# Optimization experiments

Hardware: AMD Instinct MI355X
Metric: run time of the kernel (lower is better)

The kernel has to match this reference:

```python
import jax
import jax.numpy as jnp
from jax import lax

D_MODEL = 1024
BATCH = 16
SEQ = 2048
DEPTH = 4

GRID_W = 64
CTX_LEN = 256
QBLK = 128
ROPE_THETA = 10000.0
EPS = 1e-6
NEG = -1e30
DH = 64
N_BRANCH = 4
BR_WIDTH = 8 * DH
H_A = 8
Q_LORA = 256
KV_LORA = 128
NOPE_A = 64
ROPE_A = 32
V_A = 64
H_B = 8
KV_B = 2
WINDOW = 128
H_C = 8
KH_MAX = 8
KW = 16
H_D = 8
KV_D = 2
D_FF = 256 * (-(-8 * D_MODEL // (3 * 256)))
MOD_CHUNKS = 6

IN_SPLITS = (
    ('a_cq', Q_LORA), ('a_ckv', KV_LORA), ('a_kr', ROPE_A),
    ('b_q', H_B * DH), ('b_k', KV_B * DH), ('b_v', KV_B * DH),
    ('c_q', H_C * DH), ('c_k', H_C * DH), ('c_v', H_C * DH),
    ('d_q', H_D * DH), ('d_k', KV_D * DH), ('d_v', KV_D * DH),
    ('gate', N_BRANCH * D_MODEL),
)
IN_COLS = sum(w for _, w in IN_SPLITS)


def rmsnorm(x, g):
    xf = x.astype(jnp.float32)
    y = xf * lax.rsqrt(jnp.mean(xf * xf, axis=-1, keepdims=True) + EPS)
    return (y * g.astype(jnp.float32)).astype(x.dtype)


def split_cols(p):
    out = {}
    off = 0
    for name, w in IN_SPLITS:
        out[name] = p[..., off:off + w]
        off += w
    return out


def heads(t, h):
    return t.reshape(t.shape[0], t.shape[1], h, t.shape[-1] // h)


def rope_1d(x, pos):
    d = x.shape[-1]
    inv = ROPE_THETA ** (-jnp.arange(d // 2, dtype=jnp.float32) * 2.0 / d)
    ang = pos.astype(jnp.float32)[:, None] * inv[None, :]
    cos = jnp.cos(ang)[:, None, :]
    sin = jnp.sin(ang)[:, None, :]
    xf = x.astype(jnp.float32)
    x1, x2 = xf[..., :d // 2], xf[..., d // 2:]
    return jnp.concatenate([x1 * cos - x2 * sin, x2 * cos + x1 * sin], axis=-1).astype(x.dtype)


def axial_rope(x, rows_pos, cols_pos):
    h = x.shape[-1] // 2
    return jnp.concatenate([rope_1d(x[..., :h], rows_pos), rope_1d(x[..., h:], cols_pos)], axis=-1)


def attend_dense(q, k, v, scale, sink=None):
    B, Tq, Hkv, G, dk = q.shape
    nb = Tq // QBLK
    qb = jnp.moveaxis(q.reshape(B, nb, QBLK, Hkv, G, dk), 1, 0)

    def block(qi):
        s = jnp.einsum('bqhgd,bkhd->bhgqk', qi, k, preferred_element_type=jnp.float32) * scale
        if sink is not None:
            sk = jnp.broadcast_to(sink.astype(jnp.float32)[None, :, :, None, None], s.shape[:-1] + (1,))
            p = jax.nn.softmax(jnp.concatenate([s, sk], axis=-1), axis=-1)[..., :-1]
        else:
            p = jax.nn.softmax(s, axis=-1)
        return jnp.einsum('bhgqk,bkhd->bqhgd', p.astype(v.dtype), v)

    o = lax.map(block, qb)
    return jnp.moveaxis(o, 0, 1).reshape(B, Tq, Hkv * G * v.shape[-1])


def attend_window(q, k, v, ck, cv, sink, scale):
    B, T, Hkv, G, d = q.shape
    L = ck.shape[1]
    nb = T // QBLK
    pad = ((0, 0), (QBLK, QBLK), (0, 0), (0, 0))

    def band(t):
        tp = jnp.pad(t, pad).reshape(B, nb + 2, QBLK, Hkv, t.shape[-1])
        tb = jnp.concatenate([tp[:, :-2], tp[:, 1:-1], tp[:, 2:]], axis=2)
        return jnp.moveaxis(tb, 1, 0)

    kb, vb = band(k), band(v)
    qb = jnp.moveaxis(q.reshape(B, nb, QBLK, Hkv, G, d), 1, 0)
    qi = jnp.arange(QBLK)[:, None] + QBLK
    kj = jnp.arange(3 * QBLK)[None, :]
    near = jnp.abs(qi - kj) <= WINDOW
    nloc = 3 * QBLK

    def block(args):
        n, qn, kn, vn = args
        kabs = n * QBLK - QBLK + kj
        valid = near & (kabs >= 0) & (kabs < T)
        s_loc = jnp.einsum('bqhgd,bkhd->bhgqk', qn, kn, preferred_element_type=jnp.float32) * scale
        s_loc = jnp.where(valid, s_loc, NEG)
        s_ctx = jnp.einsum('bqhgd,bkhd->bhgqk', qn, ck, preferred_element_type=jnp.float32) * scale
        s_snk = jnp.broadcast_to(sink.astype(jnp.float32)[None, :, :, None, None], s_loc.shape[:-1] + (1,))
        p = jax.nn.softmax(jnp.concatenate([s_loc, s_ctx, s_snk], axis=-1), axis=-1)
        p_loc = p[..., :nloc].astype(v.dtype)
        p_ctx = p[..., nloc:nloc + L].astype(v.dtype)
        return jnp.einsum('bhgqk,bkhd->bqhgd', p_loc, vn) + jnp.einsum('bhgqk,bkhd->bqhgd', p_ctx, cv)

    o = lax.map(block, (jnp.arange(nb), qb, kb, vb))
    return jnp.moveaxis(o, 0, 1).reshape(B, T, Hkv * G * d)


def attend_neighbourhood(q, k, v, ck, cv, rpb, scale):
    B, T, H, d = q.shape
    rows = T // GRID_W
    kh = min(KH_MAX, rows)
    nk = kh * GRID_W
    kg = k.reshape(B, rows, GRID_W, H, d)
    vg = v.reshape(B, rows, GRID_W, H, d)
    qg = jnp.moveaxis(q.reshape(B, rows, GRID_W, H, d), 1, 0)
    qc = jnp.arange(GRID_W)
    c0 = jnp.clip(qc - KW // 2, 0, GRID_W - KW)
    kc = jnp.arange(nk) % GRID_W
    kr_off = jnp.arange(nk) // GRID_W
    col_ok = (kc[None, :] >= c0[:, None]) & (kc[None, :] < c0[:, None] + KW)
    dc_idx = jnp.clip(kc[None, :] - qc[:, None], -(KW - 1), KW - 1) + (KW - 1)
    L = ck.shape[1]

    def row(args):
        r, qr = args
        r0 = jnp.clip(r - kh // 2, 0, rows - kh)
        kr = lax.dynamic_slice_in_dim(kg, r0, kh, axis=1).reshape(B, nk, H, d)
        vr = lax.dynamic_slice_in_dim(vg, r0, kh, axis=1).reshape(B, nk, H, d)
        dr_idx = jnp.clip(r0 + kr_off - r, -(KH_MAX - 1), KH_MAX - 1) + (KH_MAX - 1)
        bias = rpb[:, dr_idx[None, :], dc_idx].astype(jnp.float32)
        s_loc = jnp.einsum('bqhd,bkhd->bhqk', qr, kr, preferred_element_type=jnp.float32) * scale + bias
        s_loc = jnp.where(col_ok, s_loc, NEG)
        s_ctx = jnp.einsum('bqhd,bkhd->bhqk', qr, ck, preferred_element_type=jnp.float32) * scale
        p = jax.nn.softmax(jnp.concatenate([s_loc, s_ctx], axis=-1), axis=-1)
        p_loc = p[..., :nk].astype(v.dtype)
        p_ctx = p[..., nk:nk + L].astype(v.dtype)
        return jnp.einsum('bhqk,bkhd->bqhd', p_loc, vr) + jnp.einsum('bhqk,bkhd->bqhd', p_ctx, cv)

    o = lax.map(row, (jnp.arange(rows), qg))
    return jnp.moveaxis(o, 0, 1).reshape(B, T, H * d)


def gated_merge(gate_pre, branches, w_branch, w_out):
    o = jnp.stack(branches, axis=2)
    up = jnp.einsum('btnw,nwd->btnd', o, w_branch)
    g = jax.nn.sigmoid(gate_pre.reshape(up.shape))
    return jnp.sum(g * up, axis=2) @ w_out


def swiglu(u, w1, w2):
    a, b = jnp.split(u @ w1, 2, axis=-1)
    return (jax.nn.silu(a) * b) @ w2


def token_mixers(ux, uc, rows_pos, cols_pos, ctx_out, w_in, g_a_q, g_a_kv, w_a_uq, w_a_ukv,
                 sink_b, rpb_c, g_d_q, g_d_k, w_branch, w_out):
    B, T, _ = ux.shape
    L = uc.shape[1]
    px = split_cols(ux @ w_in)
    pc = split_cols(uc @ w_in)
    rope = lambda t: axial_rope(t, rows_pos, cols_pos)
    g_b = H_B // KV_B
    g_d = H_D // KV_D
    s_a = (NOPE_A + ROPE_A) ** -0.5
    s_h = DH ** -0.5

    def mla_q(p):
        return heads(rmsnorm(p['a_cq'], g_a_q) @ w_a_uq, H_A)

    def mla_kv(p, rotate):
        kv = heads(rmsnorm(p['a_ckv'], g_a_kv) @ w_a_ukv, H_A)
        kr = p['a_kr'][:, :, None, :]
        if rotate:
            kr = rope(kr)
        k = jnp.concatenate([kv[..., :NOPE_A], jnp.broadcast_to(kr, kv.shape[:-1] + (ROPE_A,))], axis=-1)
        return k, kv[..., NOPE_A:]

    qa = mla_q(px)
    qa = jnp.concatenate([qa[..., :NOPE_A], rope(qa[..., NOPE_A:])], axis=-1)
    ka, va = mla_kv(px, True)
    kca, vca = mla_kv(pc, False)
    oa = attend_dense(qa[:, :, :, None], jnp.concatenate([ka, kca], axis=1),
                      jnp.concatenate([va, vca], axis=1), s_a)

    qb = rope(heads(px['b_q'], H_B)).reshape(B, T, KV_B, g_b, DH)
    kb = rope(heads(px['b_k'], KV_B))
    vb = heads(px['b_v'], KV_B)
    kcb = heads(pc['b_k'], KV_B)
    vcb = heads(pc['b_v'], KV_B)
    sink = sink_b.reshape(KV_B, g_b)
    ob = attend_window(qb, kb, vb, kcb, vcb, sink, s_h)

    kcc = heads(pc['c_k'], H_C)
    vcc = heads(pc['c_v'], H_C)
    oc = attend_neighbourhood(heads(px['c_q'], H_C), heads(px['c_k'], H_C), heads(px['c_v'], H_C),
                              kcc, vcc, rpb_c, s_h)

    qd = rope(rmsnorm(heads(px['d_q'], H_D), g_d_q)).reshape(B, T, KV_D, g_d, DH)
    kd = rope(rmsnorm(heads(px['d_k'], KV_D), g_d_k))
    vd = heads(px['d_v'], KV_D)
    kcd = rmsnorm(heads(pc['d_k'], KV_D), g_d_k)
    vcd = heads(pc['d_v'], KV_D)
    od = attend_dense(qd, jnp.concatenate([kd, kcd], axis=1), jnp.concatenate([vd, vcd], axis=1), s_h)

    yx = gated_merge(px['gate'], (oa, ob, oc, od), w_branch, w_out)
    if not ctx_out:
        return yx, None

    oca = attend_dense(mla_q(pc)[:, :, :, None], kca, vca, s_a)
    ocb = attend_dense(heads(pc['b_q'], H_B).reshape(B, L, KV_B, g_b, DH), kcb, vcb, s_h, sink)
    occ = attend_dense(heads(pc['c_q'], H_C)[:, :, :, None], kcc, vcc, s_h)
    ocd = attend_dense(rmsnorm(heads(pc['d_q'], H_D), g_d_q).reshape(B, L, KV_D, g_d, DH), kcd, vcd, s_h)
    yc = gated_merge(pc['gate'], (oca, ocb, occ, ocd), w_branch, w_out)
    return yx, yc


def setup_inputs(seed: int = 0) -> dict:
    key = jax.random.key(seed)
    ks = jax.random.split(key, 23)
    f32 = jnp.float32

    def nrm(k, shape, std):
        return jax.random.normal(k, shape, f32) * std

    def gain(k, n):
        return 1.0 + 0.05 * jax.random.normal(k, (DEPTH, n), f32)

    L = DEPTH
    return {
        'x': nrm(ks[0], (BATCH, SEQ, D_MODEL), 1.0),
        'c': nrm(ks[1], (BATCH, D_MODEL), 1.0),
        'ctx': nrm(ks[2], (BATCH, CTX_LEN, D_MODEL), 1.0),
        'c_ctx': nrm(ks[3], (D_MODEL,), 1.0),
        'w_mod': nrm(ks[4], (L, D_MODEL, MOD_CHUNKS * D_MODEL), 0.5 * D_MODEL ** -0.5),
        'b_mod': nrm(ks[5], (L, MOD_CHUNKS * D_MODEL), 0.02),
        'g_pre_mix': gain(ks[6], D_MODEL),
        'g_post_mix': gain(ks[7], D_MODEL),
        'g_pre_ffn': gain(ks[8], D_MODEL),
        'g_post_ffn': gain(ks[9], D_MODEL),
        'w_in': nrm(ks[10], (L, D_MODEL, IN_COLS), D_MODEL ** -0.5),
        'g_a_q': gain(ks[11], Q_LORA),
        'g_a_kv': gain(ks[12], KV_LORA),
        'w_a_uq': nrm(ks[13], (L, Q_LORA, H_A * (NOPE_A + ROPE_A)), Q_LORA ** -0.5),
        'w_a_ukv': nrm(ks[14], (L, KV_LORA, H_A * (NOPE_A + V_A)), KV_LORA ** -0.5),
        'sink_b': nrm(ks[15], (L, H_B), 0.5),
        'rpb_c': nrm(ks[16], (L, H_C, 2 * KH_MAX - 1, 2 * KW - 1), 0.2),
        'g_d_q': gain(ks[17], DH),
        'g_d_k': gain(ks[18], DH),
        'w_branch': nrm(ks[19], (L, N_BRANCH, BR_WIDTH, D_MODEL), BR_WIDTH ** -0.5),
        'w_out': nrm(ks[20], (L, D_MODEL, D_MODEL), D_MODEL ** -0.5),
        'w_ffn_in': nrm(ks[21], (L, D_MODEL, 2 * D_FF), D_MODEL ** -0.5),
        'w_ffn_out': nrm(ks[22], (L, D_FF, D_MODEL), D_FF ** -0.5),
    }
# ... rest of the reference not shown
```

## Files before the change

kernel.hip:

```cpp
#include <hip/hip_runtime.h>
#include <hip/hip_cooperative_groups.h>
#include <cstdio>
#include <cstdint>
namespace cg = cooperative_groups;

typedef unsigned short bf16_t;
typedef short bf16x8 __attribute__((ext_vector_type(8)));
typedef short bf16x4 __attribute__((ext_vector_type(4)));
typedef float f32x4 __attribute__((ext_vector_type(4)));
typedef float f32x2 __attribute__((ext_vector_type(2)));
typedef unsigned u32x2 __attribute__((ext_vector_type(2)));
typedef unsigned u32x4 __attribute__((ext_vector_type(4)));
#define DEV __device__ __forceinline__

constexpr int DM = 1024, NBATCH = 16, SEQ = 2048, CTX = 256, DEPTH = 4;
constexpr int NCH = 2, BPC = NBATCH / NCH, LAT_C = BPC * SEQ, CTX_C = BPC * CTX, MC = LAT_C + CTX_C, MTOT = MC * NCH;
constexpr int INC = 7584, NPROJ = 3584, NWIN = 7680, PJLD = 2816, DFF = 2816, VTROWS = 1280;
#ifndef REP_G
#define REP_G 1
#endif
#ifndef REP_M
#define REP_M 1
#endif
#ifndef REP_A
#define REP_A 1
#endif
constexpr float LOG2E = 1.4426950408889634f;
constexpr int LST = 72;
constexpr int TILE_E = 128 * LST;
constexpr int SMEM_BYTES = 4 * TILE_E * 2 + 1024;

struct P {
    const float *x, *c, *ctx, *c_ctx, *w_mod, *b_mod, *g_pre_mix, *g_post_mix, *g_pre_ffn, *g_post_ffn, *w_in, *g_a_q, *g_a_kv,
        *w_a_uq, *w_a_ukv, *sink_b, *rpb_c, *g_d_q, *g_d_k, *w_branch, *w_out, *w_ffn_in, *w_ffn_out;
    float* out;
    bf16_t *WinT, *WuqT, *WukvT, *WbrT, *WoutT, *Wf1T, *Wf2T;
    float* mod; f32x2 *rt16, *rt8; float* hc;
    bf16_t *U, *YC, *PJ, *QA, *KN, *VT, *O, *MB, *ACT;
    unsigned char* G;
    unsigned* barw;
};

typedef __bf16 bf16v2 __attribute__((ext_vector_type(2)));
DEV unsigned pk_bf16(float lo, float hi) { bf16v2 v = __builtin_convertvector((f32x2){lo, hi}, bf16v2); return __builtin_bit_cast(unsigned, v); }
DEV float bf2f(unsigned short v) { return __uint_as_float(((unsigned)v) << 16); }
DEV void store4(bf16_t* p, f32x4 v) { u32x2 w; w.x = pk_bf16(v[0], v[1]); w.y = pk_bf16(v[2], v[3]); *(u32x2*)p = w; }
DEV float fexp2(float x) { return __builtin_amdgcn_exp2f(x); }
DEV float frcp(float x) { return __builtin_amdgcn_rcpf(x); }
DEV float wave_sum(float v) {
    v += __shfl_xor(v, 1); v += __shfl_xor(v, 2); v += __shfl_xor(v, 4); v += __shfl_xor(v, 8); v += __shfl_xor(v, 16); v += __shfl_xor(v, 32); return v;
}
DEV int ltid() { int t = threadIdx.x & 255; asm volatile("" : "+v"(t)); return t; }
DEV int uni(int v) { return __builtin_amdgcn_readfirstlane(v); }
DEV float xmax16(float x) { auto r = __builtin_amdgcn_permlane16_swap(__float_as_uint(x), __float_as_uint(x), false, false); return fmaxf(__uint_as_float(r[0]), __uint_as_float(r[1])); }
DEV float xmax32(float x) { auto r = __builtin_amdgcn_permlane32_swap(__float_as_uint(x), __float_as_uint(x), false, false); return fmaxf(__uint_as_float(r[0]), __uint_as_float(r[1])); }
DEV float xadd16(float x) { auto r = __builtin_amdgcn_permlane16_swap(__float_as_uint(x), __float_as_uint(x), false, false); return __uint_as_float(r[0]) + __uint_as_float(r[1]); }
DEV float xadd32(float x) { auto r = __builtin_amdgcn_permlane32_swap(__float_as_uint(x), __float_as_uint(x), false, false); return __uint_as_float(r[0]) + __uint_as_float(r[1]); }
DEV f32x4 mfma16(bf16x8 a, bf16x8 b, f32x4 c) { return __builtin_amdgcn_mfma_f32_16x16x32_bf16(a, b, c, 0, 0, 0); }

template <int NFT, bool SWAP>
DEV void gemm_mainloop(const bf16_t* __restrict__ A, int lda, const bf16_t* __restrict__ Bt, int ldb, int K, f32x4 (&acc)[NFT][4], bf16_t* sm) {
    const int tid = ltid(), lane = tid & 63, wid = uni(tid >> 6), wm = wid & 1, wn = wid >> 1, fr = lane & 15, fq = lane >> 4;
    bf16_t* sA = sm; bf16_t* sB = sm + 2 * TILE_E;
    const int lrow = tid >> 3, lc8 = (tid & 7) * 8;
    const bf16_t* ga = A + (size_t)lrow * lda + lc8;
    const bf16_t* gb = Bt + (size_t)lrow * ldb + lc8;
    u32x4 ra[4], rb[NFT];
#pragma unroll
    for (int ft = 0; ft < NFT; ++ft)
#pragma unroll
        for (int tt = 0; tt < 4; ++tt) acc[ft][tt] = (f32x4){0.f, 0.f, 0.f, 0.f};
#pragma unroll
    for (int i = 0; i < 4; ++i) ra[i] = *(const u32x4*)(ga + (size_t)(i * 32) * lda);
#pragma unroll
    for (int i = 0; i < NFT; ++i) rb[i] = *(const u32x4*)(gb + (size_t)(i * 32) * ldb);
#pragma unroll
    for (int i = 0; i < 4; ++i) *(u32x4*)(sA + (lrow + i * 32) * LST + lc8) = ra[i];
#pragma unroll
    for (int i = 0; i < NFT; ++i) *(u32x4*)(sB + (lrow + i * 32) * LST + lc8) = rb[i];
    const int nk = K >> 6;
    if (nk > 1) {
#pragma unroll
        for (int i = 0; i < 4; ++i) ra[i] = *(const u32x4*)(ga + (size_t)(i * 32) * lda + 64);
#pragma unroll
        for (int i = 0; i < NFT; ++i) rb[i] = *(const u32x4*)(gb + (size_t)(i * 32) * ldb + 64);
    }
    __syncthreads();
    for (int kt = 0; kt < nk; ++kt) {
        const int cur = kt & 1;
        if (kt + 1 < nk) {
            const int nx = cur ^ 1;
#pragma unroll
            for (int i = 0; i < 4; ++i) *(u32x4*)(sA + nx * TILE_E + (lrow + i * 32) * LST + lc8) = ra[i];
#pragma unroll
            for (int i = 0; i < NFT; ++i) *(u32x4*)(sB + nx * TILE_E + (lrow + i * 32) * LST + lc8) = rb[i];
        }
        if (kt + 2 < nk) {
            const int ko = (kt + 2) * 64;
#pragma unroll
            for (int i = 0; i < 4; ++i) ra[i] = *(const u32x4*)(ga + (size_t)(i * 32) * lda + ko);
#pragma unroll
            for (int i = 0; i < NFT; ++i) rb[i] = *(const u32x4*)(gb + (size_t)(i * 32) * ldb + ko);
        }
        __builtin_amdgcn_sched_barrier(0);
        const bf16_t* cA = sA + cur * TILE_E + (wm * 64 + fr) * LST + fq * 8;
        const bf16_t* cB = sB + cur * TILE_E + (wn * NFT * 16 + fr) * LST + fq * 8;
#pragma unroll
        for (int ks = 0; ks < 2; ++ks) {
            bf16x8 af[4], wf[NFT];
#pragma unroll
            for (int tt = 0; tt < 4; ++tt) af[tt] = *(const bf16x8*)(cA + tt * 16 * LST + ks * 32);
#pragma unroll
            for (int ft = 0; ft < NFT; ++ft) wf[ft] = *(const bf16x8*)(cB + ft * 16 * LST + ks * 32);
#pragma unroll
            for (int ft = 0; ft < NFT; ++ft)
#pragma unroll
                for (int tt = 0; tt < 4; ++tt) acc[ft][tt] = SWAP ? mfma16(af[tt], wf[ft], acc[ft][tt]) : mfma16(wf[ft], af[tt], acc[ft][tt]);
        }
        __syncthreads();
    }
}

DEV bool tile_xcd(int q, int x, int nM, int nN, int& m, int& n) {
    const int j = q >> 5, w = q & 31;
    const int pp = (((j >> 1) * 8 + x) << 1) + (j & 1);
    const int npn = nN >> 2;
    if (pp >= (nM >> 3) * npn) return false;
    const int pm = pp / npn, pn = pp - pm * npn;
    m = pm * 8 + (w & 7); n = pn * 4 + (w >> 3);
    return true;
}
#define TILE_LOOP(nM, nN) const int x_ = bid & 7, spx_ = G >> 3; int mt, nt; for (int q_ = bid >> 3; tile_xcd(q_, x_, nM, nN, mt, nt); q_ += spx_)

DEV int srccol(int mapid, int n) {
    switch (mapid) {
    case 0:
        if (n < 2816) { const int rho = n & 255; n = (n & ~255) + ((rho >> 5) & 3) * 64 + (rho >> 7) * 32 + (rho & 31); }
        if (n < 384) return n;
        if (n < 896) return n - 384 + 416;
        if (n < 1024) return n - 896 + 928;
        if (n < 1536) return n - 1024 + 1184;
        if (n < 2048) return n - 1536 + 1696;
        if (n < 2560) return n - 2048 + 2720;
        if (n < 2688) return n - 2560 + 3232;
        if (n < 2720) return n - 2688 + 384;
        if (n < 2816) return -1;
        if (n < 2944) return n - 2816 + 1056;
        if (n < 3456) return n - 2944 + 2208;
        if (n < 3584) return n - 3456 + 3360;
        return n - 3584 + 3488;
    case 1: if (n < 512) return (n >> 6) * 96 + (n & 63); { const int q = n - 512; return (q >> 5) * 96 + 64 + (q & 31); }
    case 2: if (n < 512) return (n >> 6) * 128 + (n & 63); { const int q = n - 512; return (q >> 6) * 128 + 64 + (q & 63); }
    case 4: { const int pn = n >> 8, bj = (n >> 7) & 1, wc = (n >> 5) & 3, s = (n >> 4) & 1, f = n & 15; return s * DFF + pn * 128 + bj * 64 + wc * 16 + f; }
    default: return n;
    }
}
DEV void conv_tile(const float* __restrict__ src, int lds_, int K, bf16_t* __restrict__ dst, int n0, int k0, int mapid, const float* rowscale, float* st) {
    const int tid = ltid();
    {
        const int n = tid & 63, kk = tid >> 6; const int sc_ = srccol(mapid, n0 + n);
#pragma unroll
        for (int i = 0; i < 16; ++i) {
            const int k = kk * 16 + i;
            float v = sc_ >= 0 ? src[(size_t)(k0 + k) * lds_ + sc_] : 0.f;
            if (rowscale) v *= rowscale[k0 + k];
            st[k * 65 + n] = v;
// ... 171 lines not shown
            const u32x4 w = *(const u32x4*)(src + i);
#pragma unroll
            for (int q = 0; q < 4; ++q) { const float a = __uint_as_float(w[q] << 16), b = __uint_as_float(w[q] & 0xffff0000u); ss += a * a + b * b; }
        }
        ss += __shfl_xor(ss, 1);
        if (hf == 0) s_rs[r] = rsqrtf(ss / (float)K + 1e-6f);
    }
    __syncthreads();
    f32x4 acc[4][4];
    const bf16_t* A = p.PJ + (size_t)m0 * PJLD + acol;
    if (isq) {
        const int n0 = j * 128;
        gemm_mainloop<4, false>(A, PJLD, p.WuqT + (size_t)n0 * 256, 256, 256, acc, sm);
        const int slab = n0 + wn * 64; const float qs = 0.10206207261596577f * LOG2E;
#pragma unroll
        for (int tt = 0; tt < 4; ++tt) {
            const int lr = wm * 64 + tt * 16 + fr; const int row = m0 + lr; const float rs = s_rs[lr] * qs;
            const int tok = row & 2047; const int pr = tok >> 6, pc = tok & 63;
            f32x4 v[4] = {acc[0][tt], acc[1][tt], acc[2][tt], acc[3][tt]};
            if (slab >= 512 && lat) {
#pragma unroll
                for (int ft = 0; ft < 4; ++ft) {
                    const int pos = (ft & 1) == 0 ? pr : pc;
#pragma unroll
                    for (int jj = 0; jj < 4; ++jj) {
                        const int i = (fq & 1) * 4 + jj; const f32x2 cs = p.rt8[pos * 8 + i];
                        const float xv = v[ft][jj]; const float o = __shfl_xor(xv, 32);
                        v[ft][jj] = fq < 2 ? xv * cs[0] - o * cs[1] : xv * cs[0] + o * cs[1];
                    }
                }
            }
            bf16_t* dst = p.QA + (size_t)row * 768 + slab + fq * 4;
#pragma unroll
            for (int ft = 0; ft < 4; ++ft) store4(dst + ft * 16, v[ft] * rs);
        }
    } else {
        const int n0 = (j - 6) * 128;
        if (n0 < 512) {
            gemm_mainloop<4, false>(A, PJLD, p.WukvT + (size_t)n0 * 128, 128, 128, acc, sm);
#pragma unroll
            for (int tt = 0; tt < 4; ++tt) {
                const int lr = wm * 64 + tt * 16 + fr; const float rs = s_rs[lr];
                bf16_t* dst = p.KN + (size_t)(m0 + lr) * 512 + n0 + wn * 64 + fq * 4;
#pragma unroll
                for (int ft = 0; ft < 4; ++ft) store4(dst + ft * 16, acc[ft][tt] * rs);
            }
        } else {
            gemm_mainloop<4, true>(A, PJLD, p.WukvT + (size_t)n0 * 128, 128, 128, acc, sm);
            const int vrow0 = 768 + (n0 - 512) + wn * 64;
#pragma unroll
            for (int tt = 0; tt < 4; ++tt) {
                const int lr = wm * 64 + tt * 16 + fq * 4;
                const f32x4 rs = *(const f32x4*)(s_rs + lr);
#pragma unroll
                for (int ft = 0; ft < 4; ++ft) store4(p.VT + (size_t)(vrow0 + ft * 16 + fr) * MC + m0 + lr, acc[ft][tt] * rs);
            }
        }
    }
    __syncthreads();
}

template <int MODE>
DEV void attn_item(const P& p, int layer, int item, bool ctxq, unsigned char* smraw) {
    constexpr bool GQA = (MODE == 1 || MODE == 3);
    constexpr int DQK = (MODE == 0) ? 96 : 64, NKS = DQK / 32, KST = DQK + 8;
    constexpr int KS_E = 64 * 104, VS_E = 64 * 72;
    bf16_t* Ks = (bf16_t*)smraw; bf16_t* Vs = Ks + 2 * KS_E; float* bias_s = (float*)(smraw + (2 * KS_E + 2 * VS_E) * 2);
    const int tid = ltid(), lane = tid & 63, wid = uni(tid >> 6), fr = lane & 15, fq = lane >> 4;
    const int nqt = ctxq ? (GQA ? 8 : 2) : (GQA ? 64 : 16);
    const int nh = GQA ? 2 : 8;
    const int qt = item % nqt, hh = (item / nqt) % nh, lb = item / (nqt * nh);
    const int head = GQA ? hh * 4 + wid : hh;
    const int tok0 = GQA ? qt * 32 : qt * 128 + wid * 32;
    const int qrow0 = (ctxq ? LAT_C + lb * CTX : lb * SEQ) + tok0;
    bf16x8 qf[2][NKS];
#pragma unroll
    for (int q = 0; q < 2; ++q) {
        const int row = qrow0 + q * 16 + fr;
        if (MODE == 0) {
            qf[q][0] = *(const bf16x8*)(p.QA + (size_t)row * 768 + head * 64 + fq * 8);
            qf[q][1] = *(const bf16x8*)(p.QA + (size_t)row * 768 + head * 64 + 32 + fq * 8);
            qf[q][NKS - 1] = *(const bf16x8*)(p.QA + (size_t)row * 768 + 512 + head * 32 + fq * 8);
        } else {
            const int qoff = MODE == 1 ? 384 : (MODE == 2 ? 1024 : 2048);
#pragma unroll
            for (int ks = 0; ks < NKS; ++ks) qf[q][ks] = *(const bf16x8*)(p.PJ + (size_t)row * PJLD + qoff + head * 64 + ks * 32 + fq * 8);
        }
    }
    const int koff = MODE == 1 ? 896 + hh * 64 : (MODE == 2 ? 1536 + hh * 64 : 2560 + hh * 64);
    const int vrow0 = MODE == 0 ? 768 + hh * 64 : (MODE == 1 ? hh * 64 : (MODE == 2 ? 128 + hh * 64 : 640 + hh * 64));
    int ktlo = 0, nlat = 0;
    if (!ctxq) {
        if (MODE == 0 || MODE == 3) { ktlo = 0; nlat = 32; }
        else if (MODE == 1) { const int q0 = qt * 32; const int lo = max(0, q0 - 128), hi = min(SEQ - 1, q0 + 159); ktlo = lo >> 6; nlat = (hi >> 6) - ktlo + 1; }
        else { const int r0a = min(max(2 * qt - 4, 0), 24), r0b = min(max(2 * qt + 1 - 4, 0), 24); ktlo = r0a; nlat = r0b + 8 - r0a; }
    }
    const int nt = 4 + nlat;
    const int ntf = ctxq ? 4 : ((MODE == 0 || MODE == 3) ? 36 : (MODE == 1 ? 9 : 13));
    if (MODE == 2 && !ctxq) { for (int i = tid; i < 465; i += 256) bias_s[i] = p.rpb_c[(layer * 8 + hh) * 465 + i] * LOG2E; }

    u32x4 rk[NKS], rv[2];
    auto tile_krow = [&](int it) { it = min(it, nt - 1); return it < 4 ? LAT_C + lb * CTX + it * 64 : lb * SEQ + (ktlo + it - 4) * 64; };
    auto gload = [&](int it) {
        const int krow = tile_krow(it);
#pragma unroll
        for (int i = 0; i < NKS; ++i) {
            const int id = tid + i * 256;
            if (MODE == 0) {
                const int key = id / 12, c = id - key * 12;
                const bf16_t* src = c < 8 ? p.KN + (size_t)(krow + key) * 512 + hh * 64 + c * 8 : p.PJ + (size_t)(krow + key) * PJLD + 2688 + (c - 8) * 8;
                rk[i] = *(const u32x4*)src;
            } else {
                const int key = id >> 3, c = id & 7;
                rk[i] = *(const u32x4*)(p.PJ + (size_t)(krow + key) * PJLD + koff + c * 8);
            }
        }
#pragma unroll
        for (int i = 0; i < 2; ++i) { const int id = tid + i * 256; const int dv = id >> 3, c = id & 7; rv[i] = *(const u32x4*)(p.VT + (size_t)(vrow0 + dv) * MC + krow + c * 8); }
    };
    auto lstore = [&](int buf) {
#pragma unroll
        for (int i = 0; i < NKS; ++i) {
            const int id = tid + i * 256; int key, c;
            if (MODE == 0) { key = id / 12; c = id - key * 12; } else { key = id >> 3; c = id & 7; }
            *(u32x4*)(Ks + buf * KS_E + key * KST + c * 8) = rk[i];
        }
#pragma unroll
        for (int i = 0; i < 2; ++i) { const int id = tid + i * 256; const int dv = id >> 3, c = id & 7; *(u32x4*)(Vs + buf * VS_E + dv * 72 + c * 8) = rv[i]; }
    };

    f32x4 o[4][2]; float mrun[2], lsum[2];
#pragma unroll
    for (int q = 0; q < 2; ++q) { mrun[q] = -1e30f; lsum[q] = 0.f;
#pragma unroll
        for (int d = 0; d < 4; ++d) o[d][q] = (f32x4){0.f, 0.f, 0.f, 0.f}; }

    gload(0); lstore(0); gload(1); __syncthreads();
    for (int it = 0; it < ntf; ++it) {
        const int cur = it & 1;
        if (it + 1 < ntf) lstore(cur ^ 1);
        if (it + 2 < ntf) gload(it + 2);
        __builtin_amdgcn_sched_barrier(0);
        const int kt = ktlo + it - 4;
        bool active = it < nt;
        int r = 0, r0 = 0;
        if (MODE == 2 && !ctxq && it >= 4) { r = 2 * qt + (wid >> 1); r0 = min(max(r - 4, 0), 24); active = active && (kt >= r0 && kt < r0 + 8); }
        if (active) {
            f32x4 s[4][2];
            const bf16_t* kb = Ks + cur * KS_E + fr * KST + fq * 8;
            bf16x8 kf[4][NKS];
#pragma unroll
            for (int k4 = 0; k4 < 4; ++k4)
#pragma unroll
                for (int ks = 0; ks < NKS; ++ks) kf[k4][ks] = *(const bf16x8*)(kb + k4 * 16 * KST + ks * 32);
            __builtin_amdgcn_sched_barrier(0);
#pragma unroll
            for (int k4 = 0; k4 < 4; ++k4) {
#pragma unroll
                for (int q = 0; q < 2; ++q) s[k4][q] = (f32x4){0.f, 0.f, 0.f, 0.f};
#pragma unroll
                for (int ks = 0; ks < NKS; ++ks)
#pragma unroll
                    for (int q = 0; q < 2; ++q) s[k4][q] = mfma16(kf[k4][ks], qf[q][ks], s[k4][q]);
            }
            const bf16_t* vb = Vs + cur * VS_E + fr * 72 + fq * 4;
            bf16x8 vf[4][2];
#pragma unroll
            for (int d = 0; d < 4; ++d)
#pragma unroll
                for (int kb2 = 0; kb2 < 2; ++kb2) {
                    const u32x2 lo = *(const u32x2*)(vb + d * 16 * 72 + kb2 * 32), hi = *(const u32x2*)(vb + d * 16 * 72 + kb2 * 32 + 16);
                    u32x4 w; w.x = lo.x; w.y = lo.y; w.z = hi.x; w.w = hi.y;
                    vf[d][kb2] = __builtin_bit_cast(bf16x8, w);
                }
            __builtin_amdgcn_sched_barrier(0);
            if (!ctxq && it >= 4) {
                if (MODE == 1) {
#pragma unroll
                    for (int q = 0; q < 2; ++q) {
                        const int qpos = tok0 + q * 16 + fr;
#pragma unroll
                        for (int k4 = 0; k4 < 4; ++k4)
#pragma unroll
                            for (int j = 0; j < 4; ++j) { const int d = qpos - (kt * 64 + k4 * 16 + fq * 4 + j); if (d > 128 || d < -128) s[k4][q][j] = -1e30f; }
                    }
                }
                if (MODE == 2) {
#pragma unroll
                    for (int q = 0; q < 2; ++q) {
                        const int qc = (wid & 1) * 32 + q * 16 + fr; const int c0 = min(max(qc - 8, 0), 48);
                        const int bbase = (kt - r + 7) * 31 + 15 - qc;
#pragma unroll
                        for (int k4 = 0; k4 < 4; ++k4)
#pragma unroll
                            for (int j = 0; j < 4; ++j) {
                                const int kc = k4 * 16 + fq * 4 + j; const bool ok = (kc >= c0 && kc < c0 + 16);
                                const float bv = bias_s[ok ? bbase + kc : 0];
                                s[k4][q][j] = ok ? s[k4][q][j] + bv : -1e30f;
                            }
                    }
                }
            }
            bf16x8 pf[2][2];
#pragma unroll
            for (int q = 0; q < 2; ++q) {
                float mx = -1e30f;
#pragma unroll
                for (int k4 = 0; k4 < 4; ++k4) mx = fmaxf(mx, fmaxf(fmaxf(s[k4][q][0], s[k4][q][1]), fmaxf(s[k4][q][2], s[k4][q][3])));
                mx = xmax32(xmax16(mx));
                const float mnew = fmaxf(mrun[q], mx); const float alpha = fexp2(mrun[q] - mnew); mrun[q] = mnew;
                float ps = 0.f;
#pragma unroll
                for (int k4 = 0; k4 < 4; ++k4)
#pragma unroll
                    for (int j = 0; j < 4; ++j) { const float e = fexp2(s[k4][q][j] - mnew); s[k4][q][j] = e; ps += e; }
                lsum[q] = lsum[q] * alpha + ps;
#pragma unroll
                for (int d = 0; d < 4; ++d) o[d][q] = o[d][q] * alpha;
#pragma unroll
                for (int kb2 = 0; kb2 < 2; ++kb2) {
                    u32x4 w; w.x = pk_bf16(s[2 * kb2][q][0], s[2 * kb2][q][1]); w.y = pk_bf16(s[2 * kb2][q][2], s[2 * kb2][q][3]);
                    w.z = pk_bf16(s[2 * kb2 + 1][q][0], s[2 * kb2 + 1][q][1]); w.w = pk_bf16(s[2 * kb2 + 1][q][2], s[2 * kb2 + 1][q][3]);
                    pf[q][kb2] = __builtin_bit_cast(bf16x8, w);
                }
            }
#pragma unroll
            for (int d = 0; d < 4; ++d)
#pragma unroll
                for (int kb2 = 0; kb2 < 2; ++kb2)
#pragma unroll
                    for (int q = 0; q < 2; ++q) o[d][q] = mfma16(vf[d][kb2], pf[q][kb2], o[d][q]);
        }
        __syncthreads();
    }
#pragma unroll
    for (int q = 0; q < 2; ++q) {
        float l = xadd32(xadd16(lsum[q]));
        if (MODE == 1) l += fexp2(p.sink_b[layer * 8 + head] * LOG2E - mrun[q]);
        const float inv = 1.f / l;
        bf16_t* dst = p.O + (size_t)(qrow0 + q * 16 + fr) * 2048 + MODE * 512 + head * 64 + fq * 4;
#pragma unroll
        for (int d = 0; d < 4; ++d) store4(dst + d * 16, o[d][q] * inv);
    }
}

DEV void merge_tile(const P& p, int ch, int mt, int nt, bf16_t* sm) {
    const int tid_ = ltid(), lane = tid_ & 63, wid = uni(tid_ >> 6), wm = wid & 1, wn = wid >> 1, fr = lane & 15, fq = lane >> 4;
    const int m0 = mt * 128, n0 = nt * 64;
    f32x4 tot[2][4];
#pragma unroll
    for (int ft = 0; ft < 2; ++ft)
#pragma unroll
        for (int tt = 0; tt < 4; ++tt) tot[ft][tt] = (f32x4){0.f, 0.f, 0.f, 0.f};
    for (int n = 0; n < 4; ++n) {
        f32x4 u[2][4];
        gemm_mainloop<2, false>(p.O + (size_t)m0 * 2048 + n * 512, 2048, p.WbrT + ((size_t)n * 1024 + n0) * 512, 512, 512, u, sm);
#pragma unroll
        for (int tt = 0; tt < 4; ++tt) {
            const unsigned char* gp = p.G + (size_t)(m0 + wm * 64 + tt * 16 + fr) * 4096 + n * 1024 + n0 + wn * 32 + fq * 4;
#pragma unroll
            for (int ft = 0; ft < 2; ++ft) {
                const unsigned w = *(const unsigned*)(gp + ft * 16);
                f32x4 g; g[0] = (float)(w & 255u); g[1] = (float)((w >> 8) & 255u); g[2] = (float)((w >> 16) & 255u); g[3] = (float)(w >> 24);
                tot[ft][tt] = tot[ft][tt] + (g * (1.f / 255.f)) * u[ft][tt];
            }
        }
    }
#pragma unroll
    for (int tt = 0; tt < 4; ++tt) {
        bf16_t* dst = p.MB + (size_t)(m0 + wm * 64 + tt * 16 + fr) * 1024 + n0 + wn * 32 + fq * 4;
        store4(dst, tot[0][tt]); store4(dst + 16, tot[1][tt]);
    }
}
DEV void store_tile_T(const f32x4 (&acc)[4][4], bf16_t* base, int ld, int row0, int col0) {
    const int tid_ = ltid(), lane = tid_ & 63, wid = uni(tid_ >> 6), wm = wid & 1, wn = wid >> 1, fr = lane & 15, fq = lane >> 4;
#pragma unroll
    for (int tt = 0; tt < 4; ++tt) {
        bf16_t* dst = base + (size_t)(row0 + wm * 64 + tt * 16 + fr) * ld + col0 + wn * 64 + fq * 4;
#pragma unroll
        for (int ft = 0; ft < 4; ++ft) store4(dst + ft * 16, acc[ft][tt]);
    }
}

namespace pg8 {
#define PG8_LAS __attribute__((address_space(3)))
constexpr int BM = 256, BK = 64, HALF = 128, HTB = HALF * BK * 2  , STAGE_BYTES = 8 * HTB, NXCD = 8, WGM = 8;

__host__ __device__ __forceinline__ int lds_byte(int r, int c) { const int st = (r >> 4) * 2 + (c >> 5), rr = r & 15, cc = c & 31, ob = rr * 64 + cc * 2; return st * 1024 + (ob ^ (((ob >> 9) & 1) << 5)); }
__host__ __device__ __forceinline__ void stage_rc(int b, int& R, int& C) { const int st = b / 1024, sb = b % 1024, swz = sb ^ (((sb >> 9) & 1) << 5); R = (st >> 1) * 16 + swz / 64; C = (st & 1) * 32 + (swz % 64) / 2; }
__host__ __device__ __forceinline__ int perm32(int rho) { const int n = rho >> 4, i = rho & 15; return 8 * (i >> 2) + 4 * n + (i & 3); }

// ... 124 lines not shown
struct XSched {
    int nN, nunits, G, c;
    DEV bool next(int i, pg8::Unit& u) const {
        const int L = i * G + c; if (L >= nunits) return false;
        const int U = ((nunits & 7) == 0 && (G & 7) == 0) ? (L & 7) * (nunits >> 3) + (L >> 3) : L;
        u.pm = U / nN; u.pn = U - u.pm * nN; return true;
    }
    DEV void a_ready(const pg8::Unit&) const {}
    DEV void done(const pg8::Unit&) const {}
};
struct EpiStoreT {
    static constexpr bool PERM = false, AFTER_DRAIN = false;
    bf16_t* out; int ld; int row_off;
    DEV void operator()(const f32x4 (&acc)[2][2][4][2], const pg8::Unit& u, int wr, int wc, int fr, int fq) const {
#pragma unroll
        for (int ai = 0; ai < 2; ++ai)
#pragma unroll
            for (int m = 0; m < 4; ++m) {
                bf16_t* d = out + (size_t)(row_off + u.pm * 256 + ai * 128 + wr * 64 + m * 16 + fr) * ld + u.pn * 256 + wc * 32 + fq * 4;
#pragma unroll
                for (int bj = 0; bj < 2; ++bj)
#pragma unroll
                    for (int n = 0; n < 2; ++n) store4(d + bj * 128 + n * 16, acc[ai][bj][m][n]);
            }
    }
};
struct EpiSwiglu {
    static constexpr bool PERM = false, AFTER_DRAIN = false;
    bf16_t* act;
    DEV void operator()(const f32x4 (&acc)[2][2][4][2], const pg8::Unit& u, int wr, int wc, int fr, int fq) const {
#pragma unroll
        for (int ai = 0; ai < 2; ++ai)
#pragma unroll
            for (int m = 0; m < 4; ++m) {
                bf16_t* d = act + (size_t)(u.pm * 256 + ai * 128 + wr * 64 + m * 16 + fr) * DFF + u.pn * 128 + wc * 16 + fq * 4;
#pragma unroll
                for (int bj = 0; bj < 2; ++bj) {
                    const f32x4 a = acc[ai][bj][m][0], b = acc[ai][bj][m][1]; f32x4 r;
#pragma unroll
                    for (int j = 0; j < 4; ++j) r[j] = a[j] * frcp(1.f + fexp2(-a[j] * LOG2E)) * b[j];
                    store4(d + bj * 64, r);
                }
            }
    }
};
struct EpiVT {
    static constexpr bool PERM = false, AFTER_DRAIN = false;
    bf16_t* vt;
    DEV void operator()(const f32x4 (&acc)[2][2][4][2], const pg8::Unit& u, int wr, int wc, int fr, int fq) const {
#pragma unroll
        for (int bj = 0; bj < 2; ++bj)
#pragma unroll
            for (int n = 0; n < 2; ++n) {
                bf16_t* d = vt + (size_t)(u.pn * 256 + bj * 128 + wc * 32 + n * 16 + fr) * MC + u.pm * 256 + wr * 64 + fq * 4;
#pragma unroll
                for (int ai = 0; ai < 2; ++ai)
#pragma unroll
                    for (int m = 0; m < 4; ++m) store4(d + ai * 128 + m * 16, acc[ai][bj][m][n]);
            }
    }
};
struct EpiGate {
    static constexpr bool PERM = false, AFTER_DRAIN = false;
    unsigned char* g8;
    DEV void operator()(const f32x4 (&acc)[2][2][4][2], const pg8::Unit& u, int wr, int wc, int fr, int fq) const {
#pragma unroll
        for (int ai = 0; ai < 2; ++ai)
#pragma unroll
            for (int m = 0; m < 4; ++m) {
                unsigned char* d = g8 + (size_t)(u.pm * 256 + ai * 128 + wr * 64 + m * 16 + fr) * 4096 + u.pn * 256 + wc * 32 + fq * 4;
#pragma unroll
                for (int bj = 0; bj < 2; ++bj)
#pragma unroll
                    for (int n = 0; n < 2; ++n) {
                        const f32x4 a = acc[ai][bj][m][n]; unsigned w = 0;
#pragma unroll
                        for (int j = 0; j < 4; ++j) { const float s = frcp(1.f + fexp2(-a[j] * LOG2E)); w |= ((unsigned)(s * 255.f + 0.5f)) << (8 * j); }
                        *(unsigned*)(d + bj * 128 + n * 16) = w;
                    }
            }
    }
};
struct EpiGemm1 {
    static constexpr bool PERM = false, AFTER_DRAIN = false;
    const P* pp; int layer;
    DEV void operator()(const f32x4 (&acc)[2][2][4][2], const pg8::Unit& u, int wr, int wc, int fr, int fq) const {
        const int slab = u.pn * 256 + wc * 64; const bool lat = u.pm * 256 < LAT_C;
        if (slab >= 2752) return;
#pragma unroll
        for (int ai = 0; ai < 2; ++ai)
#pragma unroll
            for (int m = 0; m < 4; ++m) {
                f32x4 v[4] = {acc[ai][0][m][0], acc[ai][0][m][1], acc[ai][1][m][0], acc[ai][1][m][1]};
                gemm1_row(v, u.pm * 256 + ai * 128 + wr * 64 + m * 16 + fr, slab, lat, *pp, layer, fq);
            }
    }
};

#define LAS __attribute__((address_space(3)))
#define XB_TMO      128
#define XB_XCNT(j)  (256  + 64 * (j))
#define XB_XSUB(j)  (1280 + 64 * (j))
#define XB_XGEN(j)  (2304 + 64 * (j))
#define XB_TOP      3328
#define XB_TOPGEN   3392
#define XCD_BAR_WORDS 3456
#define XB_SPIN_CAP (1u << 18)

__device__ __forceinline__ unsigned xb_ld(unsigned* p)              { return __hip_atomic_load(p, __ATOMIC_RELAXED, __HIP_MEMORY_SCOPE_AGENT); }
__device__ __forceinline__ unsigned xb_add(unsigned* p, unsigned v) { return __hip_atomic_fetch_add(p, v, __ATOMIC_RELAXED, __HIP_MEMORY_SCOPE_AGENT); }
__device__ __forceinline__ unsigned xb_xcc_id() { return (unsigned)__builtin_amdgcn_s_getreg((3 << 11) | 20) & 0xFu; }
// ... 184 lines not shown
```

Measured before the change: 12.38 ms.

## Swizzle LDS tiles, permute V^T layout, and defer softmax rescaling in attention

Replaces the padded LDS layouts in the GEMM mainloop and the attention K/V staging with XOR-swizzled 128/256-byte rows, aiming to cut bank conflicts and allow single 16-byte V fragment loads. The V^T producers store columns in a permuted order so each lane's eight keys are contiguous. Attention folds the running max into the MFMA accumulator init, rescales only when the new max exceeds the reference by a threshold (ballot-gated), and computes row sums with an extra MFMA against a ones vector instead of cross-lane shuffles. This adds MFMA work and relies on a bounded exponent margin for numerical safety.

```diff
diff --git a/kernel.hip b/kernel.hip
--- a/kernel.hip
+++ b/kernel.hip
@@ -61,8 +61,9 @@
 template <int NFT, bool SWAP>
 DEV void gemm_mainloop(const bf16_t* __restrict__ A, int lda, const bf16_t* __restrict__ Bt, int ldb, int K, f32x4 (&acc)[NFT][4], bf16_t* sm) {
     const int tid = ltid(), lane = tid & 63, wid = uni(tid >> 6), wm = wid & 1, wn = wid >> 1, fr = lane & 15, fq = lane >> 4;
-    bf16_t* sA = sm; bf16_t* sB = sm + 2 * TILE_E;
+    unsigned char* sA = (unsigned char*)sm; unsigned char* sB = sA + 2 * 16384;
     const int lrow = tid >> 3, lc8 = (tid & 7) * 8;
+    const int wofs = lrow * 128 + (((tid & 7) ^ (lrow & 7)) << 4);
     const bf16_t* ga = A + (size_t)lrow * lda + lc8;
     const bf16_t* gb = Bt + (size_t)lrow * ldb + lc8;
     u32x4 ra[4], rb[NFT];
@@ -75,9 +76,9 @@
 #pragma unroll
     for (int i = 0; i < NFT; ++i) rb[i] = *(const u32x4*)(gb + (size_t)(i * 32) * ldb);
 #pragma unroll
-    for (int i = 0; i < 4; ++i) *(u32x4*)(sA + (lrow + i * 32) * LST + lc8) = ra[i];
-#pragma unroll
-    for (int i = 0; i < NFT; ++i) *(u32x4*)(sB + (lrow + i * 32) * LST + lc8) = rb[i];
+    for (int i = 0; i < 4; ++i) *(u32x4*)(sA + wofs + i * 4096) = ra[i];
+#pragma unroll
+    for (int i = 0; i < NFT; ++i) *(u32x4*)(sB + wofs + i * 4096) = rb[i];
     const int nk = K >> 6;
     if (nk > 1) {
 #pragma unroll
@@ -86,14 +87,15 @@
         for (int i = 0; i < NFT; ++i) rb[i] = *(const u32x4*)(gb + (size_t)(i * 32) * ldb + 64);
     }
     __syncthreads();
+    const int rofs0 = ((0 + fq) ^ (fr & 7)) << 4, rofs1 = ((4 + fq) ^ (fr & 7)) << 4;
     for (int kt = 0; kt < nk; ++kt) {
         const int cur = kt & 1;
         if (kt + 1 < nk) {
             const int nx = cur ^ 1;
 #pragma unroll
-            for (int i = 0; i < 4; ++i) *(u32x4*)(sA + nx * TILE_E + (lrow + i * 32) * LST + lc8) = ra[i];
-#pragma unroll
-            for (int i = 0; i < NFT; ++i) *(u32x4*)(sB + nx * TILE_E + (lrow + i * 32) * LST + lc8) = rb[i];
+            for (int i = 0; i < 4; ++i) *(u32x4*)(sA + nx * 16384 + wofs + i * 4096) = ra[i];
+#pragma unroll
+            for (int i = 0; i < NFT; ++i) *(u32x4*)(sB + nx * 16384 + wofs + i * 4096) = rb[i];
         }
         if (kt + 2 < nk) {
             const int ko = (kt + 2) * 64;
@@ -103,15 +105,16 @@
             for (int i = 0; i < NFT; ++i) rb[i] = *(const u32x4*)(gb + (size_t)(i * 32) * ldb + ko);
         }
         __builtin_amdgcn_sched_barrier(0);
-        const bf16_t* cA = sA + cur * TILE_E + (wm * 64 + fr) * LST + fq * 8;
-        const bf16_t* cB = sB + cur * TILE_E + (wn * NFT * 16 + fr) * LST + fq * 8;
+        const unsigned char* cA = sA + cur * 16384 + (wm * 64 + fr) * 128;
+        const unsigned char* cB = sB + cur * 16384 + (wn * NFT * 16 + fr) * 128;
 #pragma unroll
         for (int ks = 0; ks < 2; ++ks) {
+            const int ro = ks ? rofs1 : rofs0;
             bf16x8 af[4], wf[NFT];
 #pragma unroll
-            for (int tt = 0; tt < 4; ++tt) af[tt] = *(const bf16x8*)(cA + tt * 16 * LST + ks * 32);
-#pragma unroll
-            for (int ft = 0; ft < NFT; ++ft) wf[ft] = *(const bf16x8*)(cB + ft * 16 * LST + ks * 32);
+            for (int tt = 0; tt < 4; ++tt) af[tt] = *(const bf16x8*)(cA + tt * 2048 + ro);
+#pragma unroll
+            for (int ft = 0; ft < NFT; ++ft) wf[ft] = *(const bf16x8*)(cB + ft * 2048 + ro);
 #pragma unroll
             for (int ft = 0; ft < NFT; ++ft)
 #pragma unroll
@@ -389,8 +392,9 @@
             for (int tt = 0; tt < 4; ++tt) {
                 const int lr = wm * 64 + tt * 16 + fq * 4;
                 const f32x4 rs = *(const f32x4*)(s_rs + lr);
-#pragma unroll
-                for (int ft = 0; ft < 4; ++ft) store4(p.VT + (size_t)(vrow0 + ft * 16 + fr) * MC + m0 + lr, acc[ft][tt] * rs);
+                const int lp = wm * 64 + (tt >> 1) * 32 + fq * 8 + (tt & 1) * 4;
+#pragma unroll
+                for (int ft = 0; ft < 4; ++ft) store4(p.VT + (size_t)(vrow0 + ft * 16 + fr) * MC + m0 + lp, acc[ft][tt] * rs);
             }
         }
     }
@@ -400,9 +404,10 @@
 template <int MODE>
 DEV void attn_item(const P& p, int layer, int item, bool ctxq, unsigned char* smraw) {
     constexpr bool GQA = (MODE == 1 || MODE == 3);
-    constexpr int DQK = (MODE == 0) ? 96 : 64, NKS = DQK / 32, KST = DQK + 8;
-    constexpr int KS_E = 64 * 104, VS_E = 64 * 72;
-    bf16_t* Ks = (bf16_t*)smraw; bf16_t* Vs = Ks + 2 * KS_E; float* bias_s = (float*)(smraw + (2 * KS_E + 2 * VS_E) * 2);
+    constexpr int DQK = (MODE == 0) ? 96 : 64, NKS = DQK / 32;
+    constexpr int KRB = (MODE == 0) ? 256 : 128, KM = (MODE == 0) ? 15 : 7;
+    constexpr int KT_B = 64 * KRB, VT_B = 64 * 128;
+    unsigned char* Ks = smraw; unsigned char* Vs = smraw + 32768; float* bias_s = (float*)(smraw + 49152);
     const int tid = ltid(), lane = tid & 63, wid = uni(tid >> 6), fr = lane & 15, fq = lane >> 4;
     const int nqt = ctxq ? (GQA ? 8 : 2) : (GQA ? 64 : 16);
     const int nh = GQA ? 2 : 8;
@@ -460,15 +465,16 @@
         for (int i = 0; i < NKS; ++i) {
             const int id = tid + i * 256; int key, c;
             if (MODE == 0) { key = id / 12; c = id - key * 12; } else { key = id >> 3; c = id & 7; }
-            *(u32x4*)(Ks + buf * KS_E + key * KST + c * 8) = rk[i];
-        }
-#pragma unroll
-        for (int i = 0; i < 2; ++i) { const int id = tid + i * 256; const int dv = id >> 3, c = id & 7; *(u32x4*)(Vs + buf * VS_E + dv * 72 + c * 8) = rv[i]; }
+            *(u32x4*)(Ks + buf * KT_B + key * KRB + ((c ^ (key & KM)) << 4)) = rk[i];
+        }
+#pragma unroll
+        for (int i = 0; i < 2; ++i) { const int id = tid + i * 256; const int dv = id >> 3, c = id & 7; *(u32x4*)(Vs + buf * VT_B + dv * 128 + ((c ^ (dv & 7)) << 4)) = rv[i]; }
     };
 
-    f32x4 o[4][2]; float mrun[2], lsum[2];
-#pragma unroll
-    for (int q = 0; q < 2; ++q) { mrun[q] = -1e30f; lsum[q] = 0.f;
+    f32x4 o[4][2], lo[2], negm4[2]; float mref[2];
+    const bf16x8 ones8 = __builtin_bit_cast(bf16x8, (u32x4){0x3F803F80u, 0x3F803F80u, 0x3F803F80u, 0x3F803F80u});
+#pragma unroll
+    for (int q = 0; q < 2; ++q) { mref[q] = 0.f; lo[q] = (f32x4){0.f, 0.f, 0.f, 0.f}; negm4[q] = (f32x4){0.f, 0.f, 0.f, 0.f};
 #pragma unroll
         for (int d = 0; d < 4; ++d) o[d][q] = (f32x4){0.f, 0.f, 0.f, 0.f}; }
 
@@ -484,32 +490,28 @@
         if (MODE == 2 && !ctxq && it >= 4) { r = 2 * qt + (wid >> 1); r0 = min(max(r - 4, 0), 24); active = active && (kt >= r0 && kt < r0 + 8); }
         if (active) {
             f32x4 s[4][2];
-            const bf16_t* kb = Ks + cur * KS_E + fr * KST + fq * 8;
+            const unsigned char* kb = Ks + cur * KT_B + fr * KRB;
             bf16x8 kf[4][NKS];
 #pragma unroll
             for (int k4 = 0; k4 < 4; ++k4)
 #pragma unroll
-                for (int ks = 0; ks < NKS; ++ks) kf[k4][ks] = *(const bf16x8*)(kb + k4 * 16 * KST + ks * 32);
+                for (int ks = 0; ks < NKS; ++ks) kf[k4][ks] = *(const bf16x8*)(kb + k4 * 16 * KRB + (((ks * 4 + fq) ^ (fr & KM)) << 4));
             __builtin_amdgcn_sched_barrier(0);
 #pragma unroll
             for (int k4 = 0; k4 < 4; ++k4) {
 #pragma unroll
-                for (int q = 0; q < 2; ++q) s[k4][q] = (f32x4){0.f, 0.f, 0.f, 0.f};
-#pragma unroll
-                for (int ks = 0; ks < NKS; ++ks)
+                for (int q = 0; q < 2; ++q) s[k4][q] = mfma16(kf[k4][0], qf[q][0], negm4[q]);
+#pragma unroll
+                for (int ks = 1; ks < NKS; ++ks)
 #pragma unroll
                     for (int q = 0; q < 2; ++q) s[k4][q] = mfma16(kf[k4][ks], qf[q][ks], s[k4][q]);
             }
-            const bf16_t* vb = Vs + cur * VS_E + fr * 72 + fq * 4;
+            const unsigned char* vb = Vs + cur * VT_B + fr * 128;
             bf16x8 vf[4][2];
 #pragma unroll
             for (int d = 0; d < 4; ++d)
 #pragma unroll
-                for (int kb2 = 0; kb2 < 2; ++kb2) {
-                    const u32x2 lo = *(const u32x2*)(vb + d * 16 * 72 + kb2 * 32), hi = *(const u32x2*)(vb + d * 16 * 72 + kb2 * 32 + 16);
-                    u32x4 w; w.x = lo.x; w.y = lo.y; w.z = hi.x; w.w = hi.y;
-                    vf[d][kb2] = __builtin_bit_cast(bf16x8, w);
-                }
+                for (int kb2 = 0; kb2 < 2; ++kb2) vf[d][kb2] = *(const bf16x8*)(vb + d * 16 * 128 + (((kb2 * 4 + fq) ^ (fr & 7)) << 4));
             __builtin_amdgcn_sched_barrier(0);
             if (!ctxq && it >= 4) {
                 if (MODE == 1) {
@@ -545,15 +547,21 @@
 #pragma unroll
                 for (int k4 = 0; k4 < 4; ++k4) mx = fmaxf(mx, fmaxf(fmaxf(s[k4][q][0], s[k4][q][1]), fmaxf(s[k4][q][2], s[k4][q][3])));
                 mx = xmax32(xmax16(mx));
-                const float mnew = fmaxf(mrun[q], mx); const float alpha = fexp2(mrun[q] - mnew); mrun[q] = mnew;
-                float ps = 0.f;
+                const bool need = (it == 0) || (mx > 8.f);
+                if (__builtin_amdgcn_ballot_w64(need) != 0ull) {
+                    const float delta = need ? mx : 0.f;
+                    mref[q] += delta; negm4[q] = negm4[q] - delta;
+#pragma unroll
+                    for (int k4 = 0; k4 < 4; ++k4) s[k4][q] = s[k4][q] - delta;
+                    const float alpha = fexp2(-delta);
+                    lo[q] = lo[q] * alpha;
+#pragma unroll
+                    for (int d = 0; d < 4; ++d) o[d][q] = o[d][q] * alpha;
+                }
 #pragma unroll
                 for (int k4 = 0; k4 < 4; ++k4)
 #pragma unroll
-                    for (int j = 0; j < 4; ++j) { const float e = fexp2(s[k4][q][j] - mnew); s[k4][q][j] = e; ps += e; }
-                lsum[q] = lsum[q] * alpha + ps;
-#pragma unroll
-                for (int d = 0; d < 4; ++d) o[d][q] = o[d][q] * alpha;
+                    for (int j = 0; j < 4; ++j) s[k4][q][j] = fexp2(s[k4][q][j]);
 #pragma unroll
                 for (int kb2 = 0; kb2 < 2; ++kb2) {
                     u32x4 w; w.x = pk_bf16(s[2 * kb2][q][0], s[2 * kb2][q][1]); w.y = pk_bf16(s[2 * kb2][q][2], s[2 * kb2][q][3]);
@@ -567,13 +575,17 @@
                 for (int kb2 = 0; kb2 < 2; ++kb2)
 #pragma unroll
                     for (int q = 0; q < 2; ++q) o[d][q] = mfma16(vf[d][kb2], pf[q][kb2], o[d][q]);
+#pragma unroll
+            for (int kb2 = 0; kb2 < 2; ++kb2)
+#pragma unroll
+                for (int q = 0; q < 2; ++q) lo[q] = mfma16(ones8, pf[q][kb2], lo[q]);
         }
         __syncthreads();
     }
 #pragma unroll
     for (int q = 0; q < 2; ++q) {
-        float l = xadd32(xadd16(lsum[q]));
-        if (MODE == 1) l += fexp2(p.sink_b[layer * 8 + head] * LOG2E - mrun[q]);
+        float l = lo[q][0];
+        if (MODE == 1) l += fexp2(p.sink_b[layer * 8 + head] * LOG2E - mref[q]);
         const float inv = 1.f / l;
         bf16_t* dst = p.O + (size_t)(qrow0 + q * 16 + fr) * 2048 + MODE * 512 + head * 64 + fq * 4;
 #pragma unroll
@@ -804,11 +816,11 @@
         for (int bj = 0; bj < 2; ++bj)
 #pragma unroll
             for (int n = 0; n < 2; ++n) {
-                bf16_t* d = vt + (size_t)(u.pn * 256 + bj * 128 + wc * 32 + n * 16 + fr) * MC + u.pm * 256 + wr * 64 + fq * 4;
+                bf16_t* d = vt + (size_t)(u.pn * 256 + bj * 128 + wc * 32 + n * 16 + fr) * MC + u.pm * 256 + wr * 64 + fq * 8;
 #pragma unroll
                 for (int ai = 0; ai < 2; ++ai)
 #pragma unroll
-                    for (int m = 0; m < 4; ++m) store4(d + ai * 128 + m * 16, acc[ai][bj][m][n]);
+                    for (int m = 0; m < 4; ++m) store4(d + ai * 128 + (m >> 1) * 32 + (m & 1) * 4, acc[ai][bj][m][n]);
             }
     }
 };
```

Result: faster. 11.81 ms (-4.6%).
